# Optimization experiments

Measured on AMD Instinct MI355X. Metric: run time of the kernel, lower is better.

The kernel has to match this reference:

```python
"""One inference step of a hybrid diffusion / flow-matching trunk with DEPTH layers, shared by two request groups.

Layer pattern: even layers mix tokens with grouped-query attention (QK-norm, 2-D axial rotary on latent tokens) in parallel with a Conformer convolution module; odd layers mix tokens with FNet-style 2-D Fourier mixing in parallel with a chunked gMLP spatial-gating unit. Every layer is a macaron: half-step SwiGLU FFN, token mixing, half-step SwiGLU FFN. Every sub-layer is pre-RMSNorm plus adaLN shift/scale/gate from SiLU(cond). Context tokens use cond = c_ctx and read only context tokens; latent tokens use cond = c and attend in one softmax over all context keys plus all latent keys.

Inputs:
  x_prompt (BATCH, SEQ, D_MODEL)          context tokens of new requests (group i)
  x_sample (DEC_BATCH, DEC_SEQ, D_MODEL)  noisy latent tokens on a grid of width GRID_W (group ii)
  cache_k, cache_v (DEC_BATCH, N_EVEN, PAST_LEN, N_KV_HEADS, HEAD_DIM)
      cached context keys (QK-normed, no position) and values of every attention layer
  c (DEC_BATCH, D_MODEL)  conditioning vectors of the denoising requests
  c_ctx (D_MODEL,)        learned constant modulation vector for context tokens
  followed by the weights.
Returns (y_prompt, y_sample, new_cache_k, new_cache_v):
  y_prompt (BATCH, SEQ, D_MODEL), y_sample (DEC_BATCH, DEC_SEQ, D_MODEL),
  new_cache_k, new_cache_v (BATCH, N_EVEN, SEQ, N_KV_HEADS, HEAD_DIM).
"""
import jax, jax.numpy as jnp
from jax import lax

D_MODEL = 1024
BATCH = 32
SEQ = 256
DEPTH = 4
DEC_BATCH = 4
DEC_SEQ = 1024
PAST_LEN = 512

GRID_W = 64
N_HEADS = 8
N_KV_HEADS = 2
HEAD_DIM = 64
GQA_GROUP = N_HEADS // N_KV_HEADS
AXIS_ROPE_DIM = HEAD_DIM // 2
ROPE_THETA = 10000.0
Q_BLOCK = 128
ATT_Q = N_HEADS * HEAD_DIM
ATT_KV = N_KV_HEADS * HEAD_DIM
CONV_CH = 512
CONV_K = 31
FOURIER_GROUPS = 4
FOURIER_GROUP_CH = 128
FOURIER_CH = FOURIER_GROUPS * FOURIER_GROUP_CH
SGU_GROUPS = 4
SGU_GROUP_CH = 128
SGU_CH = SGU_GROUPS * SGU_GROUP_CH
CHUNK = 128
FFN_DIM = 2816
N_SUBLAYERS = 3
N_MOD = 3 * N_SUBLAYERS
EVEN_IN = ATT_Q + 2 * ATT_KV + 2 * CONV_CH
EVEN_OUT = ATT_Q + CONV_CH
ODD_IN = FOURIER_CH + 2 * SGU_CH
ODD_OUT = FOURIER_CH + SGU_CH
N_EVEN = (DEPTH + 1) // 2
N_ODD = DEPTH // 2
RMS_EPS = 1e-6
LN_EPS = 1e-5


def rms_norm(x, g):
    xf = x.astype(jnp.float32)
    y = xf * lax.rsqrt(jnp.mean(xf * xf, axis=-1, keepdims=True) + RMS_EPS)
    return (y * g.astype(jnp.float32)).astype(x.dtype)


def layer_norm(x, g, b):
    xf = x.astype(jnp.float32)
    mu = jnp.mean(xf, axis=-1, keepdims=True)
    xc = xf - mu
    var = jnp.mean(xc * xc, axis=-1, keepdims=True)
    return (xc * lax.rsqrt(var + LN_EPS) * g.astype(jnp.float32) + b.astype(jnp.float32)).astype(x.dtype)


def adaln(cond, w, b):
    return (jax.nn.silu(cond) @ w + b).reshape(cond.shape[0], N_MOD, D_MODEL)


def modulate(x, g, shift, scale):
    return rms_norm(x, g) * (1 + scale) + shift


def swiglu(h, w_in, w_out):
    gate, up = jnp.split(h @ w_in, 2, axis=-1)
    return (jax.nn.silu(gate) * up) @ w_out


def rope_tables(rows):
    t = jnp.arange(rows * GRID_W)
    row = (t // GRID_W).astype(jnp.float32)
    col = (t % GRID_W).astype(jnp.float32)
    inv_freq = 1.0 / (ROPE_THETA ** (jnp.arange(0, AXIS_ROPE_DIM, 2, dtype=jnp.float32) / AXIS_ROPE_DIM))
    ang = jnp.concatenate([row[:, None] * inv_freq, col[:, None] * inv_freq], axis=-1)
    return jnp.cos(ang), jnp.sin(ang)


def apply_rope(x, cos, sin):
    xf = x.astype(jnp.float32).reshape(*x.shape[:-1], HEAD_DIM // 2, 2)
    x0, x1 = xf[..., 0], xf[..., 1]
    cs = cos[None, :, None, :]
    sn = sin[None, :, None, :]
    out = jnp.stack([x0 * cs - x1 * sn, x0 * sn + x1 * cs], axis=-1)
    return out.reshape(x.shape).astype(x.dtype)


def block_attention(q, k, v):
    bsz, lq = q.shape[0], q.shape[1]
    nb = lq // Q_BLOCK
    qb = q.reshape(bsz, nb, Q_BLOCK, N_KV_HEADS, GQA_GROUP, HEAD_DIM).swapaxes(0, 1)
    scale = HEAD_DIM ** -0.5

    def one_block(qblk):
        s = jnp.einsum('bqkgd,bskd->bkgqs', qblk, k).astype(jnp.float32) * scale
        p = jax.nn.softmax(s, axis=-1).astype(v.dtype)
        return jnp.einsum('bkgqs,bskd->bqkgd', p, v)

    out = lax.map(one_block, qb)
    return out.swapaxes(0, 1).reshape(bsz, lq, ATT_Q)


def depthwise_conv(x, w, b):
    y = lax.conv_general_dilated(
        x, w[:, None, :], window_strides=(1,), padding=[(CONV_K // 2, CONV_K // 2)],
        dimension_numbers=('NWC', 'WIO', 'NWC'), feature_group_count=x.shape[-1])
    return y + b


def even_mixer(h, w_in, w_out, q_g, k_g, conv_w, conv_b, cn_g, cn_b, rope, ctx_kv):
    bsz, length, _ = h.shape
    q, k, v, a = jnp.split(h @ w_in, [ATT_Q, ATT_Q + ATT_KV, ATT_Q + 2 * ATT_KV], axis=-1)
    q = rms_norm(q.reshape(bsz, length, N_HEADS, HEAD_DIM), q_g)
    k = rms_norm(k.reshape(bsz, length, N_KV_HEADS, HEAD_DIM), k_g)
    v = v.reshape(bsz, length, N_KV_HEADS, HEAD_DIM)
    if ctx_kv is None:
        own_kv = (k, v)
        attn = block_attention(q, k, v)
    else:
        cos, sin = rope
        ck, cv = ctx_kv
        attn = block_attention(apply_rope(q, cos, sin),
                               jnp.concatenate([ck, apply_rope(k, cos, sin)], axis=1),
                               jnp.concatenate([cv, v], axis=1))
        own_kv = None
    glu = a[..., :CONV_CH] * jax.nn.sigmoid(a[..., CONV_CH:])
    conv = jax.nn.silu(layer_norm(depthwise_conv(glu, conv_w, conv_b), cn_g, cn_b))
    return jnp.concatenate([attn, conv], axis=-1) @ w_out, own_kv


def odd_mixer(h, w_in, w_out, sn_g, sn_b, w_s, b_s):
    bsz, length, _ = h.shape
    f, u, v = jnp.split(h @ w_in, [FOURIER_CH, FOURIER_CH + SGU_CH], axis=-1)
    f = f.reshape(bsz, length, FOURIER_GROUPS, FOURIER_GROUP_CH).astype(jnp.float32)
    four = jnp.fft.fft2(f, axes=(1, 3), norm='ortho').real.astype(h.dtype).reshape(bsz, length, FOURIER_CH)
    v = layer_norm(v, sn_g, sn_b).reshape(bsz, length // CHUNK, CHUNK, SGU_GROUPS, SGU_GROUP_CH)
    v = jnp.einsum('gpq,bnqgc->bnpgc', w_s, v) + jnp.swapaxes(b_s, 0, 1)[:, :, None]
    sgu = u * v.reshape(bsz, length, SGU_CH)
    return jnp.concatenate([four, sgu], axis=-1) @ w_out, None


def macaron_layer(x, mod, norm_g, ffn_in, ffn_out, mixer):
    m = mod[:, :, None, :]
    x = x + 0.5 * m[:, 2] * swiglu(modulate(x, norm_g[0], m[:, 0], m[:, 1]), ffn_in[0], ffn_out[0])
    mixed, own_kv = mixer(modulate(x, norm_g[1], m[:, 3], m[:, 4]))
    x = x + m[:, 5] * mixed
    x = x + 0.5 * m[:, 8] * swiglu(modulate(x, norm_g[2], m[:, 6], m[:, 7]), ffn_in[1], ffn_out[1])
    return x, own_kv


def run_stream(x, cond, rope, ctx_k, ctx_v, w_mod, b_mod, norm_g, ffn_w_in, ffn_w_out,
               ev_w_in, ev_w_out, q_norm_g, k_norm_g, conv_w, conv_b, conv_norm_g, conv_norm_b,
               od_w_in, od_w_out, sgu_norm_g, sgu_norm_b, sgu_w, sgu_b):
    ks, vs = [], []
    for layer in range(DEPTH):
        mod = adaln(cond, w_mod[layer], b_mod[layer])
        j = layer // 2
        if layer % 2 == 0:
            ctx_kv = None if ctx_k is None else (ctx_k[:, j], ctx_v[:, j])

            def mixer(h):
                return even_mixer(h, ev_w_in[j], ev_w_out[j], q_norm_g[j], k_norm_g[j], conv_w[j],
                                  conv_b[j], conv_norm_g[j], conv_norm_b[j], rope, ctx_kv)
        else:
            def mixer(h):
                return odd_mixer(h, od_w_in[j], od_w_out[j], sgu_norm_g[j], sgu_norm_b[j],
                                 sgu_w[j], sgu_b[j])
        x, own_kv = macaron_layer(x, mod, norm_g[layer], ffn_w_in[layer], ffn_w_out[layer], mixer)
        if own_kv is not None:
            ks.append(own_kv[0])
            vs.append(own_kv[1])
    return x, ks, vs


def setup_inputs(seed: int = 0) -> dict:
    key = jax.random.key(seed)
    ks = jax.random.split(key, 25)

    def nrm(k, shape, s):
        return jax.random.normal(k, shape, jnp.float32) * s

    return {
        'x_prompt': nrm(ks[0], (BATCH, SEQ, D_MODEL), 1.0),
        'x_sample': nrm(ks[1], (DEC_BATCH, DEC_SEQ, D_MODEL), 1.0),
        'cache_k': nrm(ks[2], (DEC_BATCH, N_EVEN, PAST_LEN, N_KV_HEADS, HEAD_DIM), 1.0),
        'cache_v': nrm(ks[3], (DEC_BATCH, N_EVEN, PAST_LEN, N_KV_HEADS, HEAD_DIM), 1.0),
        'c': nrm(ks[4], (DEC_BATCH, D_MODEL), 1.0),
        'c_ctx': nrm(ks[5], (D_MODEL,), 1.0),
        'w_mod': nrm(ks[6], (DEPTH, D_MODEL, N_MOD * D_MODEL), 0.3 * D_MODEL ** -0.5),
        'b_mod': nrm(ks[7], (DEPTH, N_MOD * D_MODEL), 0.01),
        'norm_g': 1.0 + nrm(ks[8], (DEPTH, N_SUBLAYERS, D_MODEL), 0.05),
        'ffn_w_in': nrm(ks[9], (DEPTH, 2, D_MODEL, 2 * FFN_DIM), D_MODEL ** -0.5),
        'ffn_w_out': nrm(ks[10], (DEPTH, 2, FFN_DIM, D_MODEL), FFN_DIM ** -0.5),
        'ev_w_in': nrm(ks[11], (N_EVEN, D_MODEL, EVEN_IN), D_MODEL ** -0.5),
        'ev_w_out': nrm(ks[12], (N_EVEN, EVEN_OUT, D_MODEL), EVEN_OUT ** -0.5),
        'q_norm_g': 1.0 + nrm(ks[13], (N_EVEN, HEAD_DIM), 0.05),
        'k_norm_g': 1.0 + nrm(ks[14], (N_EVEN, HEAD_DIM), 0.05),
        'conv_w': nrm(ks[15], (N_EVEN, CONV_K, CONV_CH), CONV_K ** -0.5),
        'conv_b': nrm(ks[16], (N_EVEN, CONV_CH), 0.01),
        'conv_norm_g': 1.0 + nrm(ks[17], (N_EVEN, CONV_CH), 0.05),
        'conv_norm_b': nrm(ks[18], (N_EVEN, CONV_CH), 0.01),
        'od_w_in': nrm(ks[19], (N_ODD, D_MODEL, ODD_IN), D_MODEL ** -0.5),
        'od_w_out': nrm(ks[20], (N_ODD, ODD_OUT, D_MODEL), ODD_OUT ** -0.5),
        'sgu_norm_g': 1.0 + nrm(ks[21], (N_ODD, SGU_CH), 0.05),
        'sgu_norm_b': nrm(ks[22], (N_ODD, SGU_CH), 0.01),
        'sgu_w': nrm(ks[23], (N_ODD, SGU_GROUPS, CHUNK, CHUNK), CHUNK ** -0.5),
        'sgu_b': 1.0 + nrm(ks[24], (N_ODD, SGU_GROUPS, CHUNK), 0.01),
    }


def reference(x_prompt, x_sample, cache_k, cache_v, c, c_ctx, w_mod, b_mod, norm_g, ffn_w_in,
              ffn_w_out, ev_w_in, ev_w_out, q_norm_g, k_norm_g, conv_w, conv_b, conv_norm_g,
              conv_norm_b, od_w_in, od_w_out, sgu_norm_g, sgu_norm_b, sgu_w, sgu_b):
    weights = (w_mod, b_mod, norm_g, ffn_w_in, ffn_w_out, ev_w_in, ev_w_out, q_norm_g, k_norm_g,
               conv_w, conv_b, conv_norm_g, conv_norm_b, od_w_in, od_w_out, sgu_norm_g,
               sgu_norm_b, sgu_w, sgu_b)
    y_prompt, ctx_ks, ctx_vs = run_stream(x_prompt, c_ctx[None, :], None, None, None, *weights)
    new_cache_k = jnp.stack(ctx_ks, axis=1)
    new_cache_v = jnp.stack(ctx_vs, axis=1)
    rows = x_sample.shape[1] // GRID_W
    rope = rope_tables(rows)
    y_sample, _, _ = run_stream(x_sample, c, rope, cache_k, cache_v, *weights)
    return (y_prompt, y_sample, new_cache_k, new_cache_v)
```

## Files before the change

### kernel.hip

```cpp
#include <hip/hip_runtime.h>
#include <hip/hip_cooperative_groups.h>
#include <cstdio>
#include <cstdint>
namespace cg = cooperative_groups;

#ifndef DUP_MASK
#define DUP_MASK 0
#endif
#define DUPN(bit) ((DUP_MASK & (bit)) ? 2 : 1)
#ifndef ONE_LAUNCH
#define ONE_LAUNCH 1
#endif

#define LAS __attribute__((address_space(3)))
typedef unsigned short bf16_t;
typedef short bf16x8 __attribute__((ext_vector_type(8)));
typedef float f32x4 __attribute__((ext_vector_type(4)));
typedef unsigned u32x4 __attribute__((ext_vector_type(4)));
typedef unsigned u32x2 __attribute__((ext_vector_type(2)));

constexpr int D = 1024, TP = 8192, TS = 4096, T = TP + TS, FFN = 2816;
constexpr int NPH = 30;
#ifndef GT_ROWS
#define GT_ROWS 192
#endif
constexpr int GT = GT_ROWS;
constexpr float C2 = 0.125f * 1.4426950408889634f;

constexpr size_t MiB = 1u << 20;
constexpr size_t WS_WF1 = 0, WS_WF2 = 88 * MiB, WS_WEI = 132 * MiB, WS_WEO = 139 * MiB, WS_WOI = 143 * MiB, WS_WOO = 151 * MiB;
constexpr size_t WS_D256 = 155 * MiB, WS_D1024 = 156 * MiB, WS_MOD = 160 * MiB, WS_ROPE = 161 * MiB, WS_X = 162 * MiB, WS_H = 210 * MiB;
constexpr size_t WS_HID = 234 * MiB, WS_Q = 300 * MiB, WS_KP = 312 * MiB, WS_VPT = 314 * MiB, WS_KS = 316 * MiB, WS_VST = 319 * MiB;
constexpr size_t WS_GLU = 322 * MiB, WS_MIX = 346 * MiB, WS_U = 370 * MiB, WS_V = 382 * MiB, WS_FTP = 406 * MiB, WS_FTS = 422 * MiB, WS_BAR = 430 * MiB, WS_RSS = 431 * MiB, WS_GS = 432 * MiB, WS_SW = 433 * MiB, WS_END = 435 * MiB;
constexpr int SW_EI = 8 * 5 * 5632, SW_OI = SW_EI + 2 * 5 * 1792;

constexpr int LDS_BYTES = 131072 + 2048;

struct Params { const float* in[25]; float* out; unsigned char* ws; int ph_lo, ph_hi; };

__device__ __forceinline__ unsigned cvt_pk_bf16(float lo, float hi) { unsigned r; asm volatile("v_cvt_pk_bf16_f32 %0, %1, %2" : "=v"(r) : "v"(lo), "v"(hi)); return r; }
__device__ __forceinline__ bf16_t f2bf(float f) { return (bf16_t)(cvt_pk_bf16(f, 0.f) & 0xffffu); }
__device__ __forceinline__ float bf2f(unsigned h) { return __builtin_bit_cast(float, h << 16); }
__device__ __forceinline__ float wave_sum(float v) {
#pragma unroll
    for (int o = 1; o < 64; o <<= 1) v += __shfl_xor(v, o);
    return v;
}
__device__ __forceinline__ float sigmoidf_(float x) { return __builtin_amdgcn_rcpf(1.f + __expf(-x)); }
__device__ __forceinline__ float siluf_(float x) { return x * sigmoidf_(x); }

namespace pg8 {
constexpr int BM = 256, BK = 64, HALF = 128, HTB = HALF * BK * 2, NXCD = 8, WGM = 8;
__device__ __forceinline__ int lds_byte(int r, int c) { const int st = (r >> 4) * 2 + (c >> 5), rr = r & 15, cc = c & 31, ob = rr * 64 + cc * 2; return st * 1024 + (ob ^ (((ob >> 9) & 1) << 5)); }
__device__ __forceinline__ void stage_rc(int b, int& R, int& C) { const int st = b / 1024, sb = b % 1024, swz = sb ^ (((sb >> 9) & 1) << 5); R = (st >> 1) * 16 + swz / 64; C = (st & 1) * 32 + (swz % 64) / 2; }
__device__ __forceinline__ int perm32(int rho) { const int n = rho >> 4, i = rho & 15; return 8 * (i >> 2) + 4 * n + (i & 3); }

struct Unit { int pm, pn; };
struct Gemm { const bf16_t* A; const bf16_t* Bt; int M, N, K; };

struct StaticOrder {
    int nM, nN, nwg, G, c;
    __device__ void init(int M, int N, int G_, int c_, int TM = 256) { nM = M / TM; nN = N / BM; nwg = nM * nN; G = G_; c = c_; }
    __device__ bool next(int i, Unit& u) const {
        const long L = (long)i * G + c; if (L >= nwg) return false;
        int wgid = (int)L; { const int q = nwg / NXCD, r = nwg % NXCD, xcd = wgid % NXCD, off = wgid / NXCD; wgid = (xcd < r ? xcd * (q + 1) : r * (q + 1) + (xcd - r) * q) + off; }
        const int nig = WGM * nN, gid = wgid / nig, fm = gid * WGM, gsz = (nM - fm) < WGM ? (nM - fm) : WGM;
        u.pm = fm + ((wgid % nig) % gsz); u.pn = (wgid % nig) / gsz; return true;
    }
};

template <int TM, class Epi>
__device__ __forceinline__ void gemm_phase(LAS unsigned char* lds, const Gemm g, const StaticOrder& S, const Epi& E) {
    int tid_ = threadIdx.x; asm volatile("" : "+v"(tid_));
    const int tid = tid_, wid = __builtin_amdgcn_readfirstlane(tid >> 6), lane = tid & 63, wr = wid >> 2, wc = wid & 3, fr = lane & 15, fq = lane >> 4;
    const int K = g.K, nt = K / BK;
    constexpr int HA = TM / 2, HTA = HA * BK * 2, MT = TM / 64;
    constexpr int NA = (TM == 128) ? 1 : 2;
    unsigned voffA[2], voffB[2], ldsA[2];
#pragma unroll
    for (int i = 0; i < 2; ++i) { int R, C; stage_rc(tid * 16 + i * 8192, R, C); const int Rb = (R & ~31) + perm32(R & 31);
        voffB[i] = (unsigned)(Rb * K + C) * 2u;
        const bool okA = (tid * 16 + i * 8192) < HTA;
        int Ra, Ca; stage_rc(tid * 16 + (okA ? i * 8192 : 0), Ra, Ca);
        voffA[i] = (unsigned)(Ra * K + Ca) * 2u; ldsA[i] = okA ? (unsigned)i * 8192u : 0u; }
    const size_t kstep = (size_t)(BK * 2);
    const size_t hstep = (size_t)HALF * K * 2;
    const size_t tstep = 2 * hstep;
    const size_t hstepA = (size_t)HA * K * 2, tstepA = 2 * hstepA;
    const unsigned ldsw = (unsigned)wid * 1024u;
    const int aoff = lds_byte(wr * (HA / 2) + fr, fq * 8), boff = lds_byte(wc * 32 + fr, fq * 8);
#define PG8_SA(b, h) (((b) * 2 + (h)) * HTA)
#define PG8_SB(b, h) (4 * HTA + ((b) * 2 + (h)) * HTB)
#define PG8_STAGE(bufoff, gbase, voff) do { _Pragma("unroll") for (int _i = 0; _i < 2; ++_i) \
        __builtin_amdgcn_global_load_lds((const unsigned*)((const char*)(gbase) + (voff)[_i]), (LAS unsigned*)(lds + (bufoff) + ldsw + _i * 8192), 16, 0, 0); } while (0)
#define PG8_STAGEA(bufoff, gbase) do { _Pragma("unroll") for (int _i = 0; _i < NA; ++_i) \
        __builtin_amdgcn_global_load_lds((const unsigned*)((const char*)(gbase) + voffA[_i]), (LAS unsigned*)(lds + (bufoff) + ldsw + ldsA[_i]), 16, 0, 0); } while (0)
#define PG8_LDA(dst, b, h) do { _Pragma("unroll") for (int m = 0; m < MT; ++m) _Pragma("unroll") for (int k = 0; k < 2; ++k) dst[m][k] = *(const LAS bf16x8*)(lds + PG8_SA(b, h) + aoff + m * 2048 + k * 1024); } while (0)
#define PG8_LDB(dst, b, h) do { _Pragma("unroll") for (int n = 0; n < 2; ++n) _Pragma("unroll") for (int k = 0; k < 2; ++k) dst[n][k] = *(const LAS bf16x8*)(lds + PG8_SB(b, h) + boff + n * 2048 + k * 1024); } while (0)
#define PG8_MMA(ai, bj, At, Bt) do { __builtin_amdgcn_s_setprio(1); _Pragma("unroll") for (int m = 0; m < MT; ++m) _Pragma("unroll") for (int n = 0; n < 2; ++n) _Pragma("unroll") for (int k = 0; k < 2; ++k) \
        acc[ai][bj][m][n] = __builtin_amdgcn_mfma_f32_16x16x32_bf16(Bt[n][k], At[m][k], acc[ai][bj][m][n], 0, 0, 0); __builtin_amdgcn_s_setprio(0); } while (0)
#define PG8_WAIT_V(n) asm volatile("s_waitcnt vmcnt(" #n ")" ::: "memory")
#define PG8_WAIT_LOOP do { if constexpr (NA == 2) PG8_WAIT_V(8); else PG8_WAIT_V(6); } while (0)
#define PG8_WAIT_L(n) asm volatile("s_waitcnt lgkmcnt(" #n ")" ::: "memory")
#define PG8_BAR __builtin_amdgcn_s_barrier()
#define PG8_SCHED __builtin_amdgcn_sched_barrier(0)
    Unit cur, nxt; int ui = 0;
    if (!S.next(0, cur)) return;
    f32x4 acc[2][2][MT][2];
#pragma unroll
    for (int a = 0; a < 2; ++a)
#pragma unroll
        for (int b = 0; b < 2; ++b)
#pragma unroll
            for (int m = 0; m < MT; ++m)
#pragma unroll
                for (int n = 0; n < 2; ++n) acc[a][b][m][n] = (f32x4){0.f, 0.f, 0.f, 0.f};
    bf16x8 At[MT][2], B0[2][2], B1[2][2];
    const char* cA = (const char*)g.A + (size_t)cur.pm * tstepA; const char* cB = (const char*)g.Bt + (size_t)cur.pn * tstep;
    PG8_STAGE(PG8_SB(0, 0), cB, voffB); PG8_STAGE(PG8_SB(0, 1), cB + hstep, voffB); PG8_STAGEA(PG8_SA(0, 0), cA); PG8_STAGEA(PG8_SA(0, 1), cA + hstepA);
    if (wr == 1) PG8_BAR;
    if constexpr (NA == 2) PG8_WAIT_V(2); else PG8_WAIT_V(1);
    PG8_BAR;
    PG8_STAGE(PG8_SB(1, 0), cB + kstep, voffB); PG8_STAGEA(PG8_SA(1, 0), cA + kstep); PG8_STAGE(PG8_SB(1, 1), cB + hstep + kstep, voffB);
    if constexpr (NA == 2) PG8_WAIT_V(6); else PG8_WAIT_V(5);
    PG8_BAR;
    for (;;) {
        const bool has_next = S.next(ui + 1, nxt);
        const char* nA = has_next ? (const char*)g.A + (size_t)nxt.pm * tstepA : cA; const char* nB = has_next ? (const char*)g.Bt + (size_t)nxt.pn * tstep : cB;
        for (int t = 0; t < nt; t += 2) {
            const bool last = (t == nt - 2);
            const char* a1 = cA + (size_t)(t + 1) * kstep;
            const char* a2 = last ? nA : cA + (size_t)(t + 2) * kstep; const char* b2 = last ? nB : cB + (size_t)(t + 2) * kstep;
            const char* a3 = a2 + kstep; const char* b3 = b2 + kstep;
            PG8_LDB(B0, 0, 0); PG8_LDB(B1, 0, 1); PG8_SCHED; PG8_LDA(At, 0, 0); PG8_STAGEA(PG8_SA(1, 1), a1 + hstepA);
            PG8_WAIT_LOOP; PG8_WAIT_L(0); PG8_BAR; PG8_MMA(0, 0, At, B0); PG8_MMA(0, 1, At, B1); PG8_BAR; PG8_SCHED;
            PG8_LDA(At, 0, 1); PG8_STAGE(PG8_SB(0, 0), b2, voffB); PG8_STAGE(PG8_SB(0, 1), b2 + hstep, voffB); PG8_STAGEA(PG8_SA(0, 0), a2);
            PG8_WAIT_LOOP; PG8_WAIT_L(0); PG8_BAR; PG8_MMA(1, 0, At, B0); PG8_MMA(1, 1, At, B1); PG8_BAR; PG8_SCHED;
            PG8_LDB(B0, 1, 0); PG8_LDB(B1, 1, 1); PG8_SCHED; PG8_LDA(At, 1, 0); PG8_STAGEA(PG8_SA(0, 1), a2 + hstepA);
            PG8_WAIT_LOOP; PG8_WAIT_L(0); PG8_BAR; PG8_MMA(0, 0, At, B0); PG8_MMA(0, 1, At, B1); PG8_BAR; PG8_SCHED;
            PG8_LDA(At, 1, 1); PG8_STAGE(PG8_SB(1, 0), b3, voffB); PG8_STAGE(PG8_SB(1, 1), b3 + hstep, voffB); PG8_STAGEA(PG8_SA(1, 0), a3);
            PG8_WAIT_LOOP; PG8_WAIT_L(0); PG8_BAR; PG8_MMA(1, 0, At, B0); PG8_MMA(1, 1, At, B1); PG8_BAR; PG8_SCHED;
        }
        if (wr == 0) PG8_BAR;
        E(acc, cur, wr, wc, fr, fq);
        if (!has_next) break;
#pragma unroll
        for (int a = 0; a < 2; ++a)
#pragma unroll
            for (int b = 0; b < 2; ++b)
#pragma unroll
                for (int m = 0; m < MT; ++m)
#pragma unroll
                    for (int n = 0; n < 2; ++n) acc[a][b][m][n] = (f32x4){0.f, 0.f, 0.f, 0.f};
        cur = nxt; cA = nA; cB = nB; ++ui;
        if (wr == 1) PG8_BAR;
    }
    PG8_WAIT_V(0);
    PG8_BAR;
#undef PG8_SA
#undef PG8_SB
#undef PG8_STAGE
#undef PG8_STAGEA
#undef PG8_LDA
#undef PG8_LDB
#undef PG8_MMA
#undef PG8_WAIT_V
#undef PG8_WAIT_L
#undef PG8_WAIT_LOOP
#undef PG8_BAR
#undef PG8_SCHED
}
}
using pg8::Unit;
#define ACCREF(TM) const f32x4 (&acc)[2][2][(TM) / 64][2]

typedef const Params __attribute__((address_space(4)))* KP;
__device__ __forceinline__ KP kparams() { KP kp = (KP)__builtin_amdgcn_kernarg_segment_ptr(); asm volatile("" : "+s"(kp)); return kp; }
#define KIN(i) ((const float*)kparams()->in[i])
#define KWS() ((unsigned char*)kparams()->ws)
#define KOUT() ((float*)kparams()->out)

template <int TM> struct EpiSwiglu {
    static_assert(TM == 256 || TM == 128, "128/256-row tiles never straddle a conditioning group");
    bf16_t* HID; const float* rss; const float* sW; int row_base;
    __device__ __forceinline__ void operator()(ACCREF(TM), const Unit& u, int wr, int wc, int fr, int fq) const {
        const int row0 = row_base + u.pm * TM + wr * (TM / 4) + fr, col0 = u.pn * 128 + wc * 32 + fq * 8;
        const int trow = row_base + u.pm * TM, cond = trow < TP ? 0 : 1 + ((trow - TP) >> 10);
        const float* sw = sW + (size_t)cond * 5632 + u.pn * 256 + wc * 32 + fq * 8;
        const f32x4 sg0 = *(const f32x4*)(sw), sg1 = *(const f32x4*)(sw + 4), su0 = *(const f32x4*)(sw + 128), su1 = *(const f32x4*)(sw + 132);
        float rs[2][TM / 64];
#pragma unroll
        for (int ai = 0; ai < 2; ++ai)
#pragma unroll
            for (int m = 0; m < TM / 64; ++m) rs[ai][m] = rss[row0 + ai * (TM / 2) + m * 16];
#pragma unroll
        for (int ai = 0; ai < 2; ++ai)
#pragma unroll
            for (int m = 0; m < TM / 64; ++m) {
                const float r = rsqrtf(rs[ai][m] * (1.f / 1024.f) + 1e-6f);
                const f32x4 g0 = acc[ai][0][m][0] * r + sg0, g1 = acc[ai][0][m][1] * r + sg1, u0 = acc[ai][1][m][0] * r + su0, u1 = acc[ai][1][m][1] * r + su1;
                u32x4 w;
                w.x = cvt_pk_bf16(siluf_(g0[0]) * u0[0], siluf_(g0[1]) * u0[1]); w.y = cvt_pk_bf16(siluf_(g0[2]) * u0[2], siluf_(g0[3]) * u0[3]);
                w.z = cvt_pk_bf16(siluf_(g1[0]) * u1[0], siluf_(g1[1]) * u1[1]); w.w = cvt_pk_bf16(siluf_(g1[2]) * u1[2], siluf_(g1[3]) * u1[3]);
                *(u32x4*)(HID + (size_t)(row0 + ai * (TM / 2) + m * 16) * FFN + col0) = w;
            }
    }
};

template <int TM> struct EpiResid {
    int layer, sub;
    __device__ __forceinline__ void operator()(ACCREF(TM), const Unit& u, int wr, int wc, int fr, int fq) const {
        constexpr int MT = TM / 64;
        unsigned char* ws = KWS();
        const int sidx = layer * 3 + sub;
        const bool first = (sidx == 0), lastsub = (sidx == 11);
        float* X = (float*)(ws + WS_X);
        const float* xin_p = first ? KIN(0) : X; const float* xin_s = first ? KIN(1) : X + (size_t)TP * D;
        float* xout = lastsub ? KOUT() : X;
        const float* gate = (const float*)(ws + WS_MOD) + (size_t)layer * 5 * 9216 + (3 * sub + 2) * 1024;
        const float coef = (sub == 1) ? 1.f : 0.5f;
        const bool has_next = !lastsub;
        const float* gsn = (const float*)(ws + WS_GS) + (size_t)(sidx + 1) * 5 * 1024; float* rssn = (float*)(ws + WS_RSS) + (size_t)(sidx + 1) * T; bf16_t* XS = (bf16_t*)(ws + WS_H);
        const int row0 = u.pm * TM + wr * (TM / 4) + fr, col0 = u.pn * 256 + wc * 32 + fq * 8;
        const int tr0 = u.pm * TM, c_lo = tr0 < TP ? 0 : 1 + ((tr0 - TP) >> 10), c_hi = (tr0 + TM - 1) < TP ? 0 : 1 + ((tr0 + TM - 1 - TP) >> 10);
        const bool cuni = (c_lo == c_hi);
        f32x4 gvu[2][2], qu[2][2];
#pragma unroll
        for (int bj = 0; bj < 2; ++bj)
#pragma unroll
            for (int n = 0; n < 2; ++n) { gvu[bj][n] = *(const f32x4*)(gate + (size_t)c_lo * 9216 + col0 + bj * 128 + 4 * n); qu[bj][n] = *(const f32x4*)(gsn + (size_t)c_lo * 1024 + col0 + bj * 128 + 4 * n); }
#pragma unroll
        for (int ai = 0; ai < 2; ++ai) {
            f32x4 xv[MT][2][2];
#pragma unroll
            for (int m = 0; m < MT; ++m) {
                const int row = row0 + ai * (TM / 2) + m * 16;
                const int cond = row < TP ? 0 : 1 + ((row - TP) >> 10);
                const float* xi = ((row < TP) ? xin_p : (xin_s - (size_t)TP * D)) + (size_t)row * D + col0;
#pragma unroll
                for (int bj = 0; bj < 2; ++bj)
#pragma unroll
                    for (int n = 0; n < 2; ++n) xv[m][bj][n] = *(const f32x4*)(xi + bj * 128 + 4 * n);
            }
#pragma unroll
            for (int m = 0; m < MT; ++m) {
                const int row = row0 + ai * (TM / 2) + m * 16;
                const int cond = row < TP ? 0 : 1 + ((row - TP) >> 10);
                const size_t ro = (size_t)row * D + col0;
                f32x4 xn[2][2];
#pragma unroll
                for (int bj = 0; bj < 2; ++bj)
#pragma unroll
                    for (int n = 0; n < 2; ++n) xn[bj][n] = xv[m][bj][n] + (cuni ? gvu[bj][n] : *(const f32x4*)(gate + (size_t)cond * 9216 + col0 + bj * 128 + 4 * n)) * coef * acc[ai][bj][m][n];
                if (has_next) {
                    const float* gq = gsn + (size_t)cond * 1024 + col0;
                    const f32x4 q00 = cuni ? qu[0][0] : *(const f32x4*)(gq), q01 = cuni ? qu[0][1] : *(const f32x4*)(gq + 4), q10 = cuni ? qu[1][0] : *(const f32x4*)(gq + 128), q11 = cuni ? qu[1][1] : *(const f32x4*)(gq + 132);
                    float ss = 0.f;
#pragma unroll
                    for (int bj = 0; bj < 2; ++bj) {
                        const f32x4 a = xn[bj][0], c = xn[bj][1];
                        ss += a[0] * a[0] + a[1] * a[1] + a[2] * a[2] + a[3] * a[3] + c[0] * c[0] + c[1] * c[1] + c[2] * c[2] + c[3] * c[3];
                        const f32x4 sa = a * (bj ? q10 : q00), sc = c * (bj ? q11 : q01);
                        u32x4 w; w.x = cvt_pk_bf16(sa[0], sa[1]); w.y = cvt_pk_bf16(sa[2], sa[3]); w.z = cvt_pk_bf16(sc[0], sc[1]); w.w = cvt_pk_bf16(sc[2], sc[3]);
                        *(u32x4*)(XS + ro + bj * 128) = w;
                    }
                    ss += __shfl_xor(ss, 16); ss += __shfl_xor(ss, 32);
                    if (fq == 0) (void)__hip_atomic_fetch_add(rssn + row, ss, __ATOMIC_RELAXED, __HIP_MEMORY_SCOPE_AGENT);
                }
#pragma unroll
                for (int bj = 0; bj < 2; ++bj)
#pragma unroll
                    for (int n = 0; n < 2; ++n) *(f32x4*)(xout + ro + bj * 128 + 4 * n) = xn[bj][n];
            }
        }
    }
};

template <int TM> struct EpiEvenIn {
    int j, s;
    __device__ __forceinline__ void operator()(ACCREF(TM), const Unit& u, int wr, int wc, int fr, int fq) const {
        constexpr int MT = TM / 64;
        const int pn = u.pn, rowb = u.pm * TM + wr * (TM / 4) + fr;
        unsigned char* ws = KWS();
        const float* rss = (const float*)(ws + WS_RSS) + (size_t)s * T;
        const float* sWb = (const float*)(ws + WS_SW) + SW_EI + (size_t)j * 5 * 1792 + pn * 256 + wc * 32 + fq * 8;
        const int tr0 = u.pm * TM, c_lo = tr0 < TP ? 0 : 1 + ((tr0 - TP) >> 10), c_hi = (tr0 + TM - 1) < TP ? 0 : 1 + ((tr0 + TM - 1 - TP) >> 10);
        const bool cuni = (c_lo == c_hi);
        f32x4 su[2][2];
#pragma unroll
        for (int bj = 0; bj < 2; ++bj)
#pragma unroll
            for (int n = 0; n < 2; ++n) su[bj][n] = *(const f32x4*)(sWb + (size_t)c_lo * 1792 + 128 * bj + 4 * n);
        float rsv[2][MT];
#pragma unroll
        for (int ai = 0; ai < 2; ++ai)
#pragma unroll
            for (int m = 0; m < MT; ++m) rsv[ai][m] = rsqrtf(rss[rowb + ai * (TM / 2) + m * 16] * (1.f / 1024.f) + 1e-6f);
        if (pn >= 3) {
            float* glu = (float*)(ws + WS_GLU);
#pragma unroll
            for (int ai = 0; ai < 2; ++ai)
#pragma unroll
                for (int m = 0; m < MT; ++m) {
                    const int row = rowb + ai * (TM / 2) + m * 16;
                    const float rs = rsv[ai][m];
                    const float* sw = sWb + (size_t)(row < TP ? 0 : 1 + ((row - TP) >> 10)) * 1792;
                    float* o = glu + (size_t)row * 512 + (pn - 3) * 128 + wc * 32 + fq * 8;
#pragma unroll
                    for (int n = 0; n < 2; ++n) {
                        const f32x4 a = acc[ai][0][m][n] * rs + (cuni ? su[0][n] : *(const f32x4*)(sw + 4 * n)), b = acc[ai][1][m][n] * rs + (cuni ? su[1][n] : *(const f32x4*)(sw + 128 + 4 * n));
                        f32x4 r; r[0] = a[0] * sigmoidf_(b[0]); r[1] = a[1] * sigmoidf_(b[1]); r[2] = a[2] * sigmoidf_(b[2]); r[3] = a[3] * sigmoidf_(b[3]);
                        *(f32x4*)(o + 4 * n) = r;
                    }
                }
            return;
        }
        const bool isq = pn < 2, isv = (!isq) && (wc >= 2);
        const int head = isq ? pn * 4 + wc : (wc & 1);
        const float* gam = (isq ? KIN(13) : KIN(14)) + j * 64 + 8 * fq;
        f32x4 gmv[2][2];
#pragma unroll
        for (int bj = 0; bj < 2; ++bj)
#pragma unroll
            for (int n = 0; n < 2; ++n) gmv[bj][n] = *(const f32x4*)(gam + 32 * bj + 4 * n);
        const float* ropec = (const float*)(ws + WS_ROPE) + 4 * fq;
        float* ncb = KOUT() + (size_t)T * D + (isv ? (size_t)32 * 2 * 256 * 128 : 0) + (size_t)j * 256 * 128 + head * 64 + 8 * fq;
#pragma unroll 1
        for (int am = 0; am < 2 * MT; ++am) {
            const int ai = am / MT, m = am % MT;
            const int row = rowb + ai * (TM / 2) + m * 16;
            const bool samp = row >= TP;
            f32x4 v[2][2];
#pragma unroll
            for (int a2 = 0; a2 < 2; ++a2)
#pragma unroll
                for (int m2 = 0; m2 < MT; ++m2)
                    if (a2 == ai && m2 == m) {
#pragma unroll
                        for (int bj = 0; bj < 2; ++bj)
#pragma unroll
                            for (int n = 0; n < 2; ++n) v[bj][n] = acc[a2][bj][m2][n];
                    }
            {
                float rs0 = 0.f;
#pragma unroll
                for (int a2 = 0; a2 < 2; ++a2)
#pragma unroll
                    for (int m2 = 0; m2 < MT; ++m2) rs0 = (a2 == ai && m2 == m) ? rsv[a2][m2] : rs0;
                const float* sw = sWb + (size_t)(row < TP ? 0 : 1 + ((row - TP) >> 10)) * 1792;
#pragma unroll
                for (int bj = 0; bj < 2; ++bj)
#pragma unroll
                    for (int n = 0; n < 2; ++n) v[bj][n] = v[bj][n] * rs0 + (cuni ? su[bj][n] : *(const f32x4*)(sw + 128 * bj + 4 * n));
            }
            if (!isv) {
                float ss = 0.f;
#pragma unroll
                for (int bj = 0; bj < 2; ++bj)
#pragma unroll
                    for (int n = 0; n < 2; ++n) ss += v[bj][n][0] * v[bj][n][0] + v[bj][n][1] * v[bj][n][1] + v[bj][n][2] * v[bj][n][2] + v[bj][n][3] * v[bj][n][3];
                ss += __shfl_xor(ss, 16); ss += __shfl_xor(ss, 32);
                const float rs = rsqrtf(ss * (1.f / 64.f) + 1e-6f);
#pragma unroll
                for (int bj = 0; bj < 2; ++bj)
#pragma unroll
                    for (int n = 0; n < 2; ++n) v[bj][n] = v[bj][n] * gmv[bj][n] * rs;
            }
            int b, l;
            if (samp) { const int tl = row - TP; b = tl >> 10; l = tl & 1023; } else { b = row >> 8; l = row & 255; }
            if (samp && !isv) {
#pragma unroll
                for (int bj = 0; bj < 2; ++bj) {
                    const f32x4 c4 = *(const f32x4*)(ropec + l * 32 + 16 * bj), s4 = *(const f32x4*)(ropec + 32768 + l * 32 + 16 * bj);
                    f32x4 a = v[bj][0], r;
                    r[0] = a[0] * c4[0] - a[1] * s4[0]; r[1] = a[0] * s4[0] + a[1] * c4[0]; r[2] = a[2] * c4[1] - a[3] * s4[1]; r[3] = a[2] * s4[1] + a[3] * c4[1];
                    v[bj][0] = r; a = v[bj][1];
                    r[0] = a[0] * c4[2] - a[1] * s4[2]; r[1] = a[0] * s4[2] + a[1] * c4[2]; r[2] = a[2] * c4[3] - a[3] * s4[3]; r[3] = a[2] * s4[3] + a[3] * c4[3];
                    v[bj][1] = r;
                }
            }
            if (!samp && !isq) {
                float* nc = ncb + ((size_t)(b * 2) * 256 + l) * 128;
#pragma unroll
                for (int bj = 0; bj < 2; ++bj) { *(f32x4*)(nc + 32 * bj) = v[bj][0]; *(f32x4*)(nc + 32 * bj + 4) = v[bj][1]; }
            }
            if (!isv) {
                const float sc = isq ? C2 : 1.f;
                bf16_t* dst;
                if (isq) dst = (bf16_t*)(ws + WS_Q) + (size_t)row * 512 + head * 64;
                else if (samp) dst = (bf16_t*)(ws + WS_KS) + (size_t)j * 4 * 2 * 1536 * 64 + ((size_t)(b * 2 + head) * 1536 + 512 + l) * 64;
                else dst = (bf16_t*)(ws + WS_KP) + ((size_t)(b * 2 + head) * 256 + l) * 64;
#pragma unroll
                for (int bj = 0; bj < 2; ++bj) { const f32x4 a = v[bj][0] * sc, c = v[bj][1] * sc; u32x4 w; w.x = cvt_pk_bf16(a[0], a[1]); w.y = cvt_pk_bf16(a[2], a[3]); w.z = cvt_pk_bf16(c[0], c[1]); w.w = cvt_pk_bf16(c[2], c[3]);
                    *(u32x4*)(dst + 32 * bj + 8 * fq) = w; }
            } else {
                bf16_t* vt; size_t vp;
                if (samp) { vt = (bf16_t*)(ws + WS_VST) + (size_t)j * 4 * 2 * 64 * 1536 + (size_t)(b * 2 + head) * 64 * 1536 + 512 + l; vp = 1536; }
                else { vt = (bf16_t*)(ws + WS_VPT) + (size_t)(b * 2 + head) * 64 * 256 + l; vp = 256; }
#pragma unroll
                for (int bj = 0; bj < 2; ++bj)
#pragma unroll
                    for (int n = 0; n < 2; ++n)
#pragma unroll
                        for (int jj = 0; jj < 4; ++jj) vt[(size_t)(32 * bj + 8 * fq + 4 * n + jj) * vp] = f2bf(v[bj][n][jj]);
            }
        }
    }
};

template <int TM> struct EpiOddIn {
    bf16_t* FTp; bf16_t* FTs; bf16_t* U; float* V; const float* rss; const float* sW;
    __device__ __forceinline__ void operator()(ACCREF(TM), const Unit& u, int wr, int wc, int fr, int fq) const {
        const int pn = u.pn, rowb = u.pm * TM + wr * (TM / 4) + fr;
        constexpr int MT = TM / 64;
        const int tr0 = u.pm * TM, c_lo = tr0 < TP ? 0 : 1 + ((tr0 - TP) >> 10), c_hi = (tr0 + TM - 1) < TP ? 0 : 1 + ((tr0 + TM - 1 - TP) >> 10);
        const float* swb = sW + pn * 256 + wc * 32 + fq * 8;
        f32x4 su[2][2];
#pragma unroll
        for (int bj = 0; bj < 2; ++bj)
#pragma unroll
            for (int n = 0; n < 2; ++n) su[bj][n] = *(const f32x4*)(swb + (size_t)c_lo * 2048 + 128 * bj + 4 * n);
        float rsv[2][MT];
#pragma unroll
        for (int ai = 0; ai < 2; ++ai)
#pragma unroll
// ... 430 lines not shown
#pragma unroll
        for (int r = 0; r < 46; ++r) { const int tr = t0 - 15 + r; gv[r] = (tr >= bs && tr < be) ? gv[r] : 0.f; }
        float out[16];
#pragma unroll
        for (int i = 0; i < 16; ++i) out[i] = bias;
#pragma unroll
        for (int tap = 0; tap < 31; ++tap) {
            const float w = (cw + tap * 512)[(unsigned)ch];
#pragma unroll
            for (int i = 0; i < 16; ++i) out[i] += w * gv[i + tap];
        }
#pragma unroll
        for (int i = 0; i < 16; ++i) tile[i * 512 + ch] = out[i];
        __syncthreads();
#pragma unroll
        for (int tk = 0; tk < 2; ++tk) {
            const int tok = wave * 2 + tk;
            const f32x4 a = *(const f32x4*)(tile + tok * 512 + lane * 8), c = *(const f32x4*)(tile + tok * 512 + lane * 8 + 4);
            float s1 = a[0] + a[1] + a[2] + a[3] + c[0] + c[1] + c[2] + c[3];
            float s2 = a[0] * a[0] + a[1] * a[1] + a[2] * a[2] + a[3] * a[3] + c[0] * c[0] + c[1] * c[1] + c[2] * c[2] + c[3] * c[3];
#pragma unroll
            for (int o = 1; o < 64; o <<= 1) { s1 += __shfl_xor(s1, o); s2 += __shfl_xor(s2, o); }
            if (lane == 0) { const float mu = s1 * (1.f / 512.f), var = fmaxf(s2 * (1.f / 512.f) - mu * mu, 0.f); stat[tok * 2] = mu; stat[tok * 2 + 1] = rsqrtf(var + 1e-5f); }
        }
        __syncthreads();
#pragma unroll
        for (int i = 0; i < 16; ++i) {
            const float y = (out[i] - stat[2 * i]) * stat[2 * i + 1] * g + b;
            MIX[(size_t)(t0 + i) * D + 512 + ch] = f2bf(siluf_(y));
        }
        __syncthreads();
    }
}

__device__ __noinline__ void sgu_unit(const float* V, const bf16_t* U, int t0, int g, const float* sw  , const float* sb  ,
                                          const float* sng, const float* snb, bf16_t* MIX, unsigned char* lds) {
    const int tid = threadIdx.x, wave = tid >> 6, lane = tid & 63, fr = lane & 15, fq = lane >> 4;
    bf16_t* vT = (bf16_t*)lds;
    bf16_t* wS = vT + 128 * 136;
    float* st = (float*)(wS + 128 * 136);
#pragma unroll 1
    for (int hb = 0; hb < 2; ++hb) {
        f32x4 a[8], b[8];
#pragma unroll
        for (int i = 0; i < 8; ++i) { const float* vr = V + (size_t)(t0 + wave * 16 + hb * 8 + i) * 512 + lane * 8; a[i] = *(const f32x4*)vr; b[i] = *(const f32x4*)(vr + 4); }
        float s1[8], s2[8];
#pragma unroll
        for (int i = 0; i < 8; ++i) { s1[i] = a[i][0] + a[i][1] + a[i][2] + a[i][3] + b[i][0] + b[i][1] + b[i][2] + b[i][3];
            s2[i] = a[i][0] * a[i][0] + a[i][1] * a[i][1] + a[i][2] * a[i][2] + a[i][3] * a[i][3] + b[i][0] * b[i][0] + b[i][1] * b[i][1] + b[i][2] * b[i][2] + b[i][3] * b[i][3]; }
#pragma unroll
        for (int o = 1; o < 64; o <<= 1) {
#pragma unroll
            for (int i = 0; i < 8; ++i) { s1[i] += __shfl_xor(s1[i], o); s2[i] += __shfl_xor(s2[i], o); }
        }
#pragma unroll
        for (int i = 0; i < 8; ++i) if (lane == i) { const float mu = s1[i] * (1.f / 512.f), var = fmaxf(s2[i] * (1.f / 512.f) - mu * mu, 0.f); const int q = wave * 16 + hb * 8 + i; st[q * 2] = mu; st[q * 2 + 1] = rsqrtf(var + 1e-5f); }
    }
    for (int e = tid; e < 128 * 16; e += 512) { const int pp = e >> 4, q8 = (e & 15) * 8;
        const f32x4 a = *(const f32x4*)(sw + pp * 128 + q8), b = *(const f32x4*)(sw + pp * 128 + q8 + 4);
        u32x4 w; w.x = cvt_pk_bf16(a[0], a[1]); w.y = cvt_pk_bf16(a[2], a[3]); w.z = cvt_pk_bf16(b[0], b[1]); w.w = cvt_pk_bf16(b[2], b[3]);
        *(u32x4*)(wS + pp * 136 + q8) = w; }
    __syncthreads();
    for (int e = tid; e < 128 * 16; e += 512) { const int q = e & 127, c8 = (e >> 7) * 8;
        const float* vr = V + (size_t)(t0 + q) * 512 + g * 128 + c8;
        const f32x4 a = *(const f32x4*)vr, b = *(const f32x4*)(vr + 4);
        const float mu = st[q * 2], rs = st[q * 2 + 1];
        const f32x4 ga = *(const f32x4*)(sng + g * 128 + c8), gb = *(const f32x4*)(sng + g * 128 + c8 + 4), ba = *(const f32x4*)(snb + g * 128 + c8), bb = *(const f32x4*)(snb + g * 128 + c8 + 4);
        const f32x4 ya = (a - mu) * rs * ga + ba, yb = (b - mu) * rs * gb + bb;
#pragma unroll
        for (int i = 0; i < 4; ++i) { vT[(c8 + i) * 136 + q] = f2bf(ya[i]); vT[(c8 + 4 + i) * 136 + q] = f2bf(yb[i]); }
    }
    __syncthreads();
    f32x4 acc[8];
#pragma unroll
    for (int i = 0; i < 8; ++i) acc[i] = (f32x4){0.f, 0.f, 0.f, 0.f};
#pragma unroll
    for (int kk = 0; kk < 4; ++kk) {
        const bf16x8 bfr = *(const bf16x8*)(wS + (wave * 16 + fr) * 136 + kk * 32 + fq * 8);
#pragma unroll
        for (int ct = 0; ct < 8; ++ct) {
            const bf16x8 afr = *(const bf16x8*)(vT + (ct * 16 + fr) * 136 + kk * 32 + fq * 8);
            acc[ct] = __builtin_amdgcn_mfma_f32_16x16x32_bf16(afr, bfr, acc[ct], 0, 0, 0);
        }
    }
    const int pp = wave * 16 + fr; const float bias = sb[pp];
#pragma unroll
    for (int ct = 0; ct < 8; ++ct) {
        const int c = g * 128 + ct * 16 + fq * 4;
        const u32x2 uu = *(const u32x2*)(U + (size_t)(t0 + pp) * 512 + c);
        const float u0 = bf2f(uu.x & 0xffffu), u1 = bf2f(uu.x >> 16), u2 = bf2f(uu.y & 0xffffu), u3 = bf2f(uu.y >> 16);
        u32x2 w; w.x = cvt_pk_bf16(u0 * (acc[ct][0] + bias), u1 * (acc[ct][1] + bias)); w.y = cvt_pk_bf16(u2 * (acc[ct][2] + bias), u3 * (acc[ct][3] + bias));
        *(u32x2*)(MIX + (size_t)(t0 + pp) * D + 512 + c) = w;
    }
    __syncthreads();
}


__global__ void __launch_bounds__(512, 2) mega(Params p_unused) {
    extern __shared__ __attribute__((aligned(16))) unsigned char lds[];
    cg::grid_group grid = cg::this_grid();
    const int hi = kparams()->ph_hi;
    volatile LAS unsigned* bst = (volatile LAS unsigned*)((LAS unsigned char*)lds + 131072 + 64);
    if (threadIdx.x == 0) { bst[0] = 0u; bst[1] = 0u;
        if (hi - kparams()->ph_lo > 1) (void)xb_add(&((unsigned*)(KWS() + WS_BAR))[XB_XCNT(xb_xcc_id())], 1u); }
    __syncthreads();
    for (int ph = kparams()->ph_lo; ph < hi; ++ph) {
        const int G = gridDim.x;
        LAS unsigned char* ldsl = (LAS unsigned char*)lds;
        if (ph == 0) {
#ifndef NO_PRO
            for (int rp = 0; rp < DUPN(1); ++rp) { prologue((const Params*)kparams(), lds, G); __syncthreads(); }
#endif
        } else if (ph == 1) {
            if (blockIdx.x & 1) { shiftw_phase((const Params*)kparams(), G); pre_phase((const Params*)kparams(), G); }
            else { pre_phase((const Params*)kparams(), G); shiftw_phase((const Params*)kparams(), G); }
        } else {
            const int q = ph - 2, layer = q / 7, r = q % 7, j = layer >> 1;
            const int sub = (r < 2) ? 0 : (r < 5 ? 1 : 2), sidx = layer * 3 + sub;
            const bool first = (layer == 0 && sub == 0), lastsub = (layer == 3 && sub == 2);
            if (r == 0 || r == 5) {
#ifndef NO_F1
                unsigned char* ws = KWS();
                const int mat = layer * 2 + (sub >> 1);
                constexpr int M1 = 46 * 256;
                for (int rp = 0; rp < DUPN(4); ++rp) {
                    { pg8::Gemm g{(const bf16_t*)(ws + WS_H), (const bf16_t*)(ws + WS_WF1) + (size_t)mat * 5632 * D, M1, 5632, D}; pg8::StaticOrder S; S.init(M1, 5632, G, blockIdx.x, 256);
                      const EpiSwiglu<256> E{(bf16_t*)(ws + WS_HID), (const float*)(ws + WS_RSS) + (size_t)sidx * T, (const float*)(ws + WS_SW) + (size_t)mat * 5 * 5632, 0};
                      pg8::gemm_phase<256>(ldsl, g, S, E); }
                    { pg8::Gemm g{(const bf16_t*)(ws + WS_H) + (size_t)M1 * D, (const bf16_t*)(ws + WS_WF1) + (size_t)mat * 5632 * D, T - M1, 5632, D}; pg8::StaticOrder S; S.init(T - M1, 5632, G, G - 1 - (int)blockIdx.x, 128);
                      const EpiSwiglu<128> E{(bf16_t*)(ws + WS_HID), (const float*)(ws + WS_RSS) + (size_t)sidx * T, (const float*)(ws + WS_SW) + (size_t)mat * 5 * 5632, M1};
                      pg8::gemm_phase<128>(ldsl, g, S, E); }
                }
#endif
            } else if (r == 1 || r == 6 || r == 4) {
#ifndef NO_F2
                unsigned char* ws = KWS();
                const int mat = layer * 2 + (sub >> 1);
                pg8::Gemm g;
                if (r == 4) g = pg8::Gemm{(const bf16_t*)(ws + WS_MIX), (const bf16_t*)(ws + ((layer & 1) ? WS_WOO : WS_WEO)) + (size_t)j * D * D, T, D, D};
                else g = pg8::Gemm{(const bf16_t*)(ws + WS_HID), (const bf16_t*)(ws + WS_WF2) + (size_t)mat * D * FFN, T, D, FFN};
                pg8::StaticOrder S; S.init(T, D, G, blockIdx.x, GT);
                const EpiResid<GT> ER{layer, sub};
                pg8::gemm_phase<GT>(ldsl, g, S, ER);
#endif
            } else if ((layer & 1) == 0) {
                if (r == 2) {
#ifndef NO_EI
                    unsigned char* ws = KWS();
                    pg8::Gemm g{(const bf16_t*)(ws + WS_H), (const bf16_t*)(ws + WS_WEI) + (size_t)j * 1792 * D, T, 1792, D}; pg8::StaticOrder S; S.init(T, 1792, G, blockIdx.x, GT);
                    const EpiEvenIn<GT> E{j, sidx};
                    for (int rp = 0; rp < DUPN(8); ++rp) pg8::gemm_phase<GT>(ldsl, g, S, E);
#endif
                } else {
                    for (int pass = 0; pass < 2; ++pass) {
                    const bool conv_pass = ((pass == 0) == ((blockIdx.x & 1) != 0));
#ifndef NO_ATT
                    for (int rp = 0; rp < (conv_pass ? 0 : DUPN(16)); ++rp) {
                    unsigned char* ws = KWS();
                    const bf16_t* Ks = (const bf16_t*)(ws + WS_KS) + (size_t)j * 4 * 2 * 1536 * 64; const bf16_t* VsT = (const bf16_t*)(ws + WS_VST) + (size_t)j * 4 * 2 * 64 * 1536;
                    bf16_t* MIX = (bf16_t*)(ws + WS_MIX);
                    for (int u = blockIdx.x; u < 768; u += G) {
                        if (u < 256) { const int b = u >> 6, h = (u >> 3) & 7, qt = u & 7, kvh = h >> 2;
                            attn_unit((const bf16_t*)(ws + WS_Q), TP + b * 1024 + qt * 128, h, Ks + (size_t)(b * 2 + kvh) * 1536 * 64, VsT + (size_t)(b * 2 + kvh) * 64 * 1536, 1536, MIX, lds);
                        } else { const int v = u - 256, b = v >> 4, h = (v >> 1) & 7, qt = v & 1, kvh = h >> 2;
                            attn_unit((const bf16_t*)(ws + WS_Q), b * 256 + qt * 128, h, (const bf16_t*)(ws + WS_KP) + (size_t)(b * 2 + kvh) * 256 * 64, (const bf16_t*)(ws + WS_VPT) + (size_t)(b * 2 + kvh) * 64 * 256, 256, MIX, lds); }
                    }
                    }
#endif
#ifndef NO_CONV
                    for (int rp = 0; rp < (conv_pass ? DUPN(32) : 0); ++rp) {
                    unsigned char* ws = KWS();
                    conv_phase((const float*)(ws + WS_GLU), KIN(15) + (size_t)j * 31 * 512, KIN(16) + j * 512, KIN(17) + j * 512, KIN(18) + j * 512, (bf16_t*)(ws + WS_MIX), lds, G);
                    }
#endif
                    __syncthreads();
                    }
                }
            } else {
                if (r == 2) {
#ifndef NO_OI
                    unsigned char* ws = KWS();
                    pg8::Gemm g{(const bf16_t*)(ws + WS_H), (const bf16_t*)(ws + WS_WOI) + (size_t)j * 2048 * D, T, 2048, D}; pg8::StaticOrder S; S.init(T, 2048, G, blockIdx.x, GT);
                    const EpiOddIn<GT> E{(bf16_t*)(ws + WS_FTP), (bf16_t*)(ws + WS_FTS), (bf16_t*)(ws + WS_U), (float*)(ws + WS_V), (const float*)(ws + WS_RSS) + (size_t)sidx * T, (const float*)(ws + WS_SW) + SW_OI + (size_t)j * 5 * 2048};
                    for (int rp = 0; rp < DUPN(8); ++rp) pg8::gemm_phase<GT>(ldsl, g, S, E);
#endif
                } else {
#ifndef NO_FOUR
                    for (int which = 0; which < 2 * DUPN(64); ++which) {
                        unsigned char* ws = KWS();
                        pg8::Gemm g; pg8::StaticOrder S; EpiFourier E;
                        if ((which & 1) == 0) { g = pg8::Gemm{(const bf16_t*)(ws + WS_D1024), (const bf16_t*)(ws + WS_FTS), 1024, 2048, 2048}; S.init(1024, 2048, G, blockIdx.x); E = EpiFourier{(bf16_t*)(ws + WS_MIX), TP, 1024}; }
                        else { g = pg8::Gemm{(const bf16_t*)(ws + WS_D256), (const bf16_t*)(ws + WS_FTP), 256, 16384, 512}; S.init(256, 16384, G, (blockIdx.x + G - (32 % G)) % G); E = EpiFourier{(bf16_t*)(ws + WS_MIX), 0, 256}; }
                        pg8::gemm_phase<256>(ldsl, g, S, E);
                    }
#endif
#ifndef NO_SGU
                    for (int rp = 0; rp < DUPN(128); ++rp) {
                    unsigned char* ws = KWS();
                    const bool g256 = (G == 256);
                    for (int u = g256 ? (blockIdx.x >= 32 ? 255 - (int)blockIdx.x : 384) : (int)blockIdx.x; u < 384; u += (g256 ? 224 : G)) {
                        const int ch = u >> 2, g = u & 3;
                        sgu_unit((const float*)(ws + WS_V), (const bf16_t*)(ws + WS_U), ch * 128, g, KIN(23) + ((size_t)j * 4 + g) * 128 * 128, KIN(24) + (j * 4 + g) * 128,
                                 KIN(21) + j * 512, KIN(22) + j * 512, (bf16_t*)(ws + WS_MIX), lds);
                    }
                    }
#endif
                }
            }
        }
        if (ph + 1 < hi) {
            unsigned* bar = (unsigned*)(KWS() + WS_BAR);
            if (hi > (1 << 20)) grid.sync();
            xcd_barrier(bar, bst); if (DUP_MASK & 256) xcd_barrier(bar, bst);
        }
    }
}

extern "C" void kernel_launch(void* const* d_in, const int* in_sizes, int n_in, void* d_out, int out_size, void* d_ws, size_t ws_size, hipStream_t stream) {
    static int grid = 0;
    if (grid == 0) {
        if (n_in != 25 || ws_size < WS_END) { fprintf(stderr, "kernel_launch: unexpected n_in %d / ws_size %zu\n", n_in, ws_size); grid = -1; return; }
        int dev = 0, cus = 0, per_cu = 0;
        hipGetDevice(&dev);
        hipDeviceGetAttribute(&cus, hipDeviceAttributeMultiprocessorCount, dev);
        if (hipFuncSetAttribute((const void*)mega, hipFuncAttributeMaxDynamicSharedMemorySize, LDS_BYTES) != hipSuccess) { fprintf(stderr, "kernel_launch: hipFuncSetAttribute failed\n"); grid = -1; return; }
        if (hipOccupancyMaxActiveBlocksPerMultiprocessor(&per_cu, (const void*)mega, 512, LDS_BYTES) != hipSuccess || per_cu < 1) { fprintf(stderr, "kernel_launch: occupancy query failed (%d)\n", per_cu); grid = -1; return; }
        grid = cus;
    }
    if (grid < 0) return;
    if (hipMemsetAsync((char*)d_ws + WS_BAR, 0, XCD_BAR_WORDS * 4, stream) != hipSuccess) { fprintf(stderr, "kernel_launch: hipMemsetAsync failed\n"); return; }
    Params p{};
    for (int i = 0; i < 25; ++i) p.in[i] = (const float*)d_in[i];
    p.out = (float*)d_out; p.ws = (unsigned char*)d_ws;
#if ONE_LAUNCH
    p.ph_lo = 0; p.ph_hi = NPH;
    void* args[] = {&p};
    hipError_t e = hipLaunchCooperativeKernel((const void*)mega, dim3(grid), dim3(512), args, LDS_BYTES, stream);
    if (e != hipSuccess) fprintf(stderr, "cooperative launch failed: %s (grid %d)\n", hipGetErrorString(e), grid);
#else
    for (int ph = 0; ph < NPH; ++ph) { p.ph_lo = ph; p.ph_hi = ph + 1; hipLaunchKernelGGL(mega, dim3(grid), dim3(512), LDS_BYTES, stream, p); }
#endif
}
```

Baseline: 2.599 ms.

## Store residual stream in fp16 between sublayers and drop attention/conv pass interleave

The residual stream X between sublayers is now stored as packed fp16 instead of fp32. This halves the read and write traffic in the residual epilogue, and only the first sublayer reads the fp32 inputs while only the last writes fp32 output. Separately, the two-pass interleave of attention and conv work by block parity is removed, so every block runs attention units and then the conv phase in order. The fp16 residual trades accuracy and range for bandwidth.

```diff
diff --git a/kernel.hip b/kernel.hip
--- a/kernel.hip
+++ b/kernel.hip
@@ -41,6 +41,10 @@
 __device__ __forceinline__ unsigned cvt_pk_bf16(float lo, float hi) { unsigned r; asm volatile("v_cvt_pk_bf16_f32 %0, %1, %2" : "=v"(r) : "v"(lo), "v"(hi)); return r; }
 __device__ __forceinline__ bf16_t f2bf(float f) { return (bf16_t)(cvt_pk_bf16(f, 0.f) & 0xffffu); }
 __device__ __forceinline__ float bf2f(unsigned h) { return __builtin_bit_cast(float, h << 16); }
+typedef _Float16 f16x2 __attribute__((ext_vector_type(2)));
+__device__ __forceinline__ unsigned pk_f16(float lo, float hi) { const f16x2 v = {(_Float16)lo, (_Float16)hi}; return __builtin_bit_cast(unsigned, v); }
+__device__ __forceinline__ float f16lo(unsigned w) { return (float)__builtin_bit_cast(f16x2, w)[0]; }
+__device__ __forceinline__ float f16hi(unsigned w) { return (float)__builtin_bit_cast(f16x2, w)[1]; }
 __device__ __forceinline__ float wave_sum(float v) {
 #pragma unroll
     for (int o = 1; o < 64; o <<= 1) v += __shfl_xor(v, o);
@@ -214,9 +218,9 @@
         unsigned char* ws = KWS();
         const int sidx = layer * 3 + sub;
         const bool first = (sidx == 0), lastsub = (sidx == 11);
-        float* X = (float*)(ws + WS_X);
-        const float* xin_p = first ? KIN(0) : X; const float* xin_s = first ? KIN(1) : X + (size_t)TP * D;
-        float* xout = lastsub ? KOUT() : X;
+        bf16_t* Xb = (bf16_t*)(ws + WS_X);
+        const float* xin_p = KIN(0); const float* xin_s = KIN(1);
+        float* xout = KOUT();
         const float* gate = (const float*)(ws + WS_MOD) + (size_t)layer * 5 * 9216 + (3 * sub + 2) * 1024;
         const float coef = (sub == 1) ? 1.f : 0.5f;
         const bool has_next = !lastsub;
@@ -236,11 +240,20 @@
             for (int m = 0; m < MT; ++m) {
                 const int row = row0 + ai * (TM / 2) + m * 16;
                 const int cond = row < TP ? 0 : 1 + ((row - TP) >> 10);
-                const float* xi = ((row < TP) ? xin_p : (xin_s - (size_t)TP * D)) + (size_t)row * D + col0;
-#pragma unroll
-                for (int bj = 0; bj < 2; ++bj)
-#pragma unroll
-                    for (int n = 0; n < 2; ++n) xv[m][bj][n] = *(const f32x4*)(xi + bj * 128 + 4 * n);
+                if (first) {
+                    const float* xi = ((row < TP) ? xin_p : (xin_s - (size_t)TP * D)) + (size_t)row * D + col0;
+#pragma unroll
+                    for (int bj = 0; bj < 2; ++bj)
+#pragma unroll
+                        for (int n = 0; n < 2; ++n) xv[m][bj][n] = *(const f32x4*)(xi + bj * 128 + 4 * n);
+                } else {
+#pragma unroll
+                    for (int bj = 0; bj < 2; ++bj) {
+                        const u32x4 w = *(const u32x4*)(Xb + (size_t)row * D + col0 + bj * 128);
+                        xv[m][bj][0] = (f32x4){f16lo(w.x), f16hi(w.x), f16lo(w.y), f16hi(w.y)};
+                        xv[m][bj][1] = (f32x4){f16lo(w.z), f16hi(w.z), f16lo(w.w), f16hi(w.w)};
+                    }
+                }
             }
 #pragma unroll
             for (int m = 0; m < MT; ++m) {
@@ -267,10 +280,16 @@
                     ss += __shfl_xor(ss, 16); ss += __shfl_xor(ss, 32);
                     if (fq == 0) (void)__hip_atomic_fetch_add(rssn + row, ss, __ATOMIC_RELAXED, __HIP_MEMORY_SCOPE_AGENT);
                 }
-#pragma unroll
-                for (int bj = 0; bj < 2; ++bj)
-#pragma unroll
-                    for (int n = 0; n < 2; ++n) *(f32x4*)(xout + ro + bj * 128 + 4 * n) = xn[bj][n];
+                if (lastsub) {
+#pragma unroll
+                    for (int bj = 0; bj < 2; ++bj)
+#pragma unroll
+                        for (int n = 0; n < 2; ++n) *(f32x4*)(xout + ro + bj * 128 + 4 * n) = xn[bj][n];
+                } else {
+#pragma unroll
+                    for (int bj = 0; bj < 2; ++bj) { const f32x4 a = xn[bj][0], c = xn[bj][1]; u32x4 w; w.x = pk_f16(a[0], a[1]); w.y = pk_f16(a[2], a[3]); w.z = pk_f16(c[0], c[1]); w.w = pk_f16(c[2], c[3]);
+                        *(u32x4*)(Xb + ro + bj * 128) = w; }
+                }
             }
         }
     }
@@ -1007,10 +1026,8 @@
                     for (int rp = 0; rp < DUPN(8); ++rp) pg8::gemm_phase<GT>(ldsl, g, S, E);
 #endif
                 } else {
-                    for (int pass = 0; pass < 2; ++pass) {
-                    const bool conv_pass = ((pass == 0) == ((blockIdx.x & 1) != 0));
 #ifndef NO_ATT
-                    for (int rp = 0; rp < (conv_pass ? 0 : DUPN(16)); ++rp) {
+                    for (int rp = 0; rp < DUPN(16); ++rp) {
                     unsigned char* ws = KWS();
                     const bf16_t* Ks = (const bf16_t*)(ws + WS_KS) + (size_t)j * 4 * 2 * 1536 * 64; const bf16_t* VsT = (const bf16_t*)(ws + WS_VST) + (size_t)j * 4 * 2 * 64 * 1536;
                     bf16_t* MIX = (bf16_t*)(ws + WS_MIX);
@@ -1023,13 +1040,11 @@
                     }
 #endif
 #ifndef NO_CONV
-                    for (int rp = 0; rp < (conv_pass ? DUPN(32) : 0); ++rp) {
+                    for (int rp = 0; rp < DUPN(32); ++rp) {
                     unsigned char* ws = KWS();
                     conv_phase((const float*)(ws + WS_GLU), KIN(15) + (size_t)j * 31 * 512, KIN(16) + j * 512, KIN(17) + j * 512, KIN(18) + j * 512, (bf16_t*)(ws + WS_MIX), lds, G);
                     }
 #endif
-                    __syncthreads();
-                    }
                 }
             } else {
                 if (r == 2) {
```

Measured after the change: 2.510 ms. 3.4% less time.
